# Kernel tuning notes

Hardware: AMD Instinct MI355X
Metric: run time of the kernel (lower is better)

The kernel has to match this reference:

```python
import jax
import jax.numpy as jnp
from jax import lax

D_MODEL = 1024
BATCH = 4
SEQ = 8192
DEPTH = 4


HEAD_DIM = 64
N_MIX_HEADS = D_MODEL // HEAD_DIM
HEADS_A = (3 * N_MIX_HEADS) // 8
HEADS_B = (3 * N_MIX_HEADS) // 8
HEADS_C = N_MIX_HEADS - HEADS_A - HEADS_B
Q_LORA = D_MODEL // 4
KV_LORA = D_MODEL // 8
QK_NOPE = HEAD_DIM
QK_ROPE = HEAD_DIM // 2
V_DIM_A = HEAD_DIM
DILATED_PAIRS = ((128, 1), (512, 4), (2048, 16))
GRID_W = 64
NA_ROWS = 8
NA_COLS = 16
NA_QCOLS = 16
NA_KCOLS = 2 * NA_COLS
D_FF = 4 * D_MODEL
ROPE_THETA = 10000.0
Q_BLOCK = 128
NORM_EPS = 1e-6
NEG_INF = -1e30

COLS_A = Q_LORA + KV_LORA + QK_ROPE
COLS_B = 3 * HEADS_B * HEAD_DIM
COLS_C = 3 * HEADS_C * HEAD_DIM
IN_COLS = COLS_A + COLS_B + COLS_C
WIDTH_A = HEADS_A * V_DIM_A
WIDTH_B = HEADS_B * HEAD_DIM
WIDTH_C = HEADS_C * HEAD_DIM
MIX_WIDTH = WIDTH_A + WIDTH_B + WIDTH_C


def rms_norm(x, g):
    xf = x.astype(jnp.float32)
    y = xf * lax.rsqrt(jnp.mean(xf * xf, axis=-1, keepdims=True) + NORM_EPS)
    return (y * g.astype(jnp.float32)).astype(x.dtype)


def rope(x, pos):
    half = x.shape[-1] // 2
    inv_freq = ROPE_THETA ** (-jnp.arange(half, dtype=jnp.float32) / half)
    ang = pos[:, None] * inv_freq[None, :]
    cos = jnp.cos(ang)[None, :, None, :]
    sin = jnp.sin(ang)[None, :, None, :]
    x1 = x[..., :half].astype(jnp.float32)
    x2 = x[..., half:].astype(jnp.float32)
    return jnp.concatenate([x1 * cos - x2 * sin, x1 * sin + x2 * cos], axis=-1).astype(x.dtype)


def dense_attention(q, k, v):
    b, s, h, dq = q.shape
    scale = dq ** -0.5
    qb = q.reshape(b, s // Q_BLOCK, Q_BLOCK, h, dq).transpose(1, 0, 2, 3, 4)

    def one_block(q_blk):
        sc = jnp.einsum('bqhd,bkhd->bhqk', q_blk, k, preferred_element_type=jnp.float32) * scale
        p = jax.nn.softmax(sc, axis=-1)
        return jnp.einsum('bhqk,bkhd->bqhd', p.astype(v.dtype), v)

    o = lax.map(one_block, qb)
    return o.transpose(1, 0, 2, 3, 4).reshape(b, s, h, v.shape[-1])


def banded_attention(q, k, v, half):
    bq, n, h, d = q.shape
    blk = half
    nb = -(-n // blk)
    n_pad = nb * blk
    qp = jnp.pad(q, ((0, 0), (0, n_pad - n), (0, 0), (0, 0))).reshape(bq, nb, blk, h, d)
    pad_kv = ((0, 0), (blk, n_pad - n + blk), (0, 0), (0, 0))
    kp = jnp.pad(k, pad_kv).reshape(bq, nb + 2, blk, h, d)
    vp = jnp.pad(v, pad_kv).reshape(bq, nb + 2, blk, h, d)
    kw = jnp.concatenate([kp[:, :-2], kp[:, 1:-1], kp[:, 2:]], axis=2)
    vw = jnp.concatenate([vp[:, :-2], vp[:, 1:-1], vp[:, 2:]], axis=2)
    q_idx = jnp.arange(n_pad).reshape(nb, blk)
    k_idx = jnp.arange(nb)[:, None] * blk - blk + jnp.arange(3 * blk)[None, :]
    mask = ((jnp.abs(q_idx[:, :, None] - k_idx[:, None, :]) <= half)
            & (k_idx[:, None, :] >= 0) & (k_idx[:, None, :] < n))
    sc = jnp.einsum('bnqhd,bnkhd->bnhqk', qp, kw, preferred_element_type=jnp.float32) * (d ** -0.5)
    sc = jnp.where(mask[None, :, None], sc, NEG_INF)
    m = jnp.max(sc, axis=-1, keepdims=True)
    p = jnp.exp(sc - m)
    den = jnp.sum(p, axis=-1)
    o = jnp.einsum('bnhqk,bnkhd->bnqhd', p.astype(v.dtype), vw).astype(jnp.float32)
    o = o / den.transpose(0, 1, 3, 2)[..., None]
    lse = (m[..., 0] + jnp.log(den)).transpose(0, 1, 3, 2)
    o = o.reshape(bq, n_pad, h, d)[:, :n]
    lse = lse.reshape(bq, n_pad, h)[:, :n]
    return o, lse


def dilated_sliding_attention(q, k, v):
    b, s, h, d = q.shape
    outs, lses = [], []
    for window, dil in DILATED_PAIRS:
        n = s // dil
        qc = q.reshape(b, n, dil, h, d).transpose(0, 2, 1, 3, 4).reshape(b * dil, n, h, d)
        kc = k.reshape(b, n, dil, h, d).transpose(0, 2, 1, 3, 4).reshape(b * dil, n, h, d)
        vc = v.reshape(b, n, dil, h, d).transpose(0, 2, 1, 3, 4).reshape(b * dil, n, h, d)
        o, lse = banded_attention(qc, kc, vc, window // (2 * dil))
        outs.append(o.reshape(b, dil, n, h, d).transpose(0, 2, 1, 3, 4).reshape(b, s, h, d))
        lses.append(lse.reshape(b, dil, n, h).transpose(0, 2, 1, 3).reshape(b, s, h))
    w = jax.nn.softmax(jnp.stack(lses, axis=-1), axis=-1)
    o = jnp.sum(jnp.stack(outs, axis=-1) * w[:, :, :, None, :], axis=-1)
    return o.astype(q.dtype)


def neighbourhood_attention(q, k, v, rpb):
    b, s, h, d = q.shape
    rows = s // GRID_W
    kr_win = min(NA_ROWS, rows)
    q_rows = kr_win
    k_rows = min(2 * kr_win, rows)
    nrb = -(-rows // q_rows)
    rows_pad = nrb * q_rows
    ncb = GRID_W // NA_QCOLS
    qg = jnp.pad(q.reshape(b, rows, GRID_W, h, d), ((0, 0), (0, rows_pad - rows), (0, 0), (0, 0), (0, 0)))
    qg = qg.reshape(b, nrb, q_rows, ncb, NA_QCOLS, h, d).transpose(0, 1, 3, 2, 4, 5, 6)
    r_q = jnp.arange(rows_pad).reshape(nrb, q_rows)
    r_start = jnp.clip(r_q - kr_win // 2, 0, rows - kr_win)
    c_q = jnp.arange(GRID_W).reshape(ncb, NA_QCOLS)
    c_start = jnp.clip(c_q - NA_COLS // 2, 0, GRID_W - NA_COLS)
    kr_idx = (jnp.clip(jnp.arange(nrb) * q_rows - kr_win // 2, 0, rows - k_rows)[:, None]
              + jnp.arange(k_rows)[None, :])
    kc_idx = (jnp.clip(jnp.arange(ncb) * NA_QCOLS - NA_COLS // 2, 0, GRID_W - NA_KCOLS)[:, None]
              + jnp.arange(NA_KCOLS)[None, :])
    kgrid = k.reshape(b, rows, GRID_W, h, d)
    vgrid = v.reshape(b, rows, GRID_W, h, d)
    ri = kr_idx[:, None, :, None]
    ci = kc_idx[None, :, None, :]
    kg = kgrid[:, ri, ci]
    vg = vgrid[:, ri, ci]
    row_ok = (kr_idx[:, None, :] >= r_start[:, :, None]) & (kr_idx[:, None, :] < r_start[:, :, None] + kr_win)
    col_ok = (kc_idx[:, None, :] >= c_start[:, :, None]) & (kc_idx[:, None, :] < c_start[:, :, None] + NA_COLS)
    dr = jnp.clip(kr_idx[:, None, :] - r_q[:, :, None], -(NA_ROWS - 1), NA_ROWS - 1) + (NA_ROWS - 1)
    dc = jnp.clip(kc_idx[:, None, :] - c_q[:, :, None], -(NA_COLS - 1), NA_COLS - 1) + (NA_COLS - 1)
    bias = rpb[:, dr[:, None, :, None, :, None], dc[None, :, None, :, None, :]]
    mask = row_ok[:, None, :, None, :, None] & col_ok[None, :, None, :, None, :]
    sc = jnp.einsum('bnmiphd,bnmjqhd->bnmhipjq', qg, kg, preferred_element_type=jnp.float32) * (d ** -0.5)
    sc = sc + bias.transpose(1, 2, 0, 3, 4, 5, 6).astype(jnp.float32)[None]
    sc = jnp.where(mask[:, :, None][None], sc, NEG_INF)
    shp = sc.shape
    p = jax.nn.softmax(sc.reshape(shp[:-2] + (k_rows * NA_KCOLS,)), axis=-1).reshape(shp)
    o = jnp.einsum('bnmhipjq,bnmjqhd->bnmiphd', p.astype(v.dtype), vg)
    o = o.transpose(0, 1, 3, 2, 4, 5, 6).reshape(b, rows_pad, GRID_W, h, d)[:, :rows]
    return o.reshape(b, s, h, d)


def setup_inputs(seed: int = 0) -> dict:
    key = jax.random.key(seed)
    ks = jax.random.split(key, 16)

    def normal(k, shape, scale):
        return jax.random.normal(k, shape, dtype=jnp.float32) * scale

    def gain(k, shape):
        return 1.0 + 0.02 * jax.random.normal(k, shape, dtype=jnp.float32)

    return {
        "x": normal(ks[0], (BATCH, SEQ, D_MODEL), 1.0),
        "g_mix": gain(ks[1], (DEPTH, D_MODEL)),
        "w_in": normal(ks[2], (DEPTH, D_MODEL, IN_COLS), D_MODEL ** -0.5),
        "q_norm": gain(ks[3], (DEPTH, Q_LORA)),
        "w_uq": normal(ks[4], (DEPTH, Q_LORA, HEADS_A * (QK_NOPE + QK_ROPE)), Q_LORA ** -0.5),
        "kv_norm": gain(ks[5], (DEPTH, KV_LORA)),
        "w_ukv": normal(ks[6], (DEPTH, KV_LORA, HEADS_A * (QK_NOPE + V_DIM_A)), KV_LORA ** -0.5),
        "rpb": normal(ks[7], (DEPTH, HEADS_C, 2 * NA_ROWS - 1, 2 * NA_COLS - 1), 0.1),
        "out_norm_a": gain(ks[8], (DEPTH, WIDTH_A)),
        "out_norm_b": gain(ks[9], (DEPTH, WIDTH_B)),
        "out_norm_c": gain(ks[10], (DEPTH, WIDTH_C)),
        "w_out": normal(ks[11], (DEPTH, MIX_WIDTH, D_MODEL), MIX_WIDTH ** -0.5),
        "g_mlp": gain(ks[12], (DEPTH, D_MODEL)),
        "w_mlp_in": normal(ks[13], (DEPTH, D_MODEL, D_FF), D_MODEL ** -0.5),
        "w_mlp_out": normal(ks[14], (DEPTH, D_FF, D_MODEL), D_FF ** -0.5),
        "g_final": gain(ks[15], (D_MODEL,)),
    }


def reference(x, g_mix, w_in, q_norm, w_uq, kv_norm, w_ukv, rpb, out_norm_a, out_norm_b, out_norm_c,
              w_out, g_mlp, w_mlp_in, w_mlp_out, g_final):
    b, s, _ = x.shape
    pos = jnp.arange(s, dtype=jnp.float32)
    for l in range(DEPTH):
        h = rms_norm(x, g_mix[l])
        proj = h @ w_in[l]
        p_a = proj[..., :COLS_A]
        p_b = proj[..., COLS_A:COLS_A + COLS_B]
        p_c = proj[..., COLS_A + COLS_B:]
        c_q = p_a[..., :Q_LORA]
        c_kv = p_a[..., Q_LORA:Q_LORA + KV_LORA]
        k_pe = p_a[..., Q_LORA + KV_LORA:]
        qa = (rms_norm(c_q, q_norm[l]) @ w_uq[l]).reshape(b, s, HEADS_A, QK_NOPE + QK_ROPE)
        kva = (rms_norm(c_kv, kv_norm[l]) @ w_ukv[l]).reshape(b, s, HEADS_A, QK_NOPE + V_DIM_A)
        k_pe = jnp.broadcast_to(rope(k_pe[:, :, None, :], pos), (b, s, HEADS_A, QK_ROPE))
        qa = jnp.concatenate([qa[..., :QK_NOPE], rope(qa[..., QK_NOPE:], pos)], axis=-1)
        ka = jnp.concatenate([kva[..., :QK_NOPE], k_pe], axis=-1)
        o_a = dense_attention(qa, ka, kva[..., QK_NOPE:])
        pb = p_b.reshape(b, s, 3, HEADS_B, HEAD_DIM)
        o_b = dilated_sliding_attention(rope(pb[:, :, 0], pos), rope(pb[:, :, 1], pos), pb[:, :, 2])
        pc = p_c.reshape(b, s, 3, HEADS_C, HEAD_DIM)
        o_c = neighbourhood_attention(pc[:, :, 0], pc[:, :, 1], pc[:, :, 2], rpb[l])
        mixed = jnp.concatenate([
            rms_norm(o_a.reshape(b, s, WIDTH_A), out_norm_a[l]),
            rms_norm(o_b.reshape(b, s, WIDTH_B), out_norm_b[l]),
            rms_norm(o_c.reshape(b, s, WIDTH_C), out_norm_c[l]),
        ], axis=-1)
        x = x + mixed @ w_out[l]
        h2 = rms_norm(x, g_mlp[l])
        x = x + jnp.square(jax.nn.relu(h2 @ w_mlp_in[l])) @ w_mlp_out[l]
    return rms_norm(x, g_final)
```

## Files before the change

### kernel.hip

```cpp
#include <hip/hip_runtime.h>
#include <hip/hip_cooperative_groups.h>
#include <cstdio>
#include <cmath>
#include <cstring>
namespace cg = cooperative_groups;

#ifndef ONE_LAUNCH
#define ONE_LAUNCH 1
#endif

#define DI __device__ __forceinline__
typedef unsigned short bf16_t;
typedef short bf16x8 __attribute__((ext_vector_type(8)));
typedef short s16x4 __attribute__((ext_vector_type(4)));
typedef float f32x16 __attribute__((ext_vector_type(16)));
typedef float f32x2 __attribute__((ext_vector_type(2)));
typedef float f32x4 __attribute__((ext_vector_type(4)));
typedef __bf16 bf2_t __attribute__((ext_vector_type(2)));
typedef unsigned u32x4 __attribute__((ext_vector_type(4)));
typedef unsigned u32x2 __attribute__((ext_vector_type(2)));
typedef __attribute__((address_space(3))) s16x4 lds_s16x4;

constexpr int SEQ = 8192, NB = 4, NTOK = NB * SEQ, DM = 1024, NLAYER = 4;
constexpr int N_IN_PAD = 2560, N_UQ_PAD = 768, N_UKV = 768, DFF = 4096;
constexpr int NTHR = 512;

constexpr size_t SZ_XB = (size_t)NTOK * DM * 2;
constexpr size_t SZ_WIN = (size_t)N_IN_PAD * 1024 * 2, SZ_WUQ = (size_t)N_UQ_PAD * 256 * 2, SZ_WUKV = (size_t)N_UKV * 128 * 2,
                 SZ_WOUT = (size_t)1024 * 1024 * 2, SZ_W1 = (size_t)DFF * 1024 * 2, SZ_W2 = (size_t)1024 * DFF * 2;
constexpr size_t LW_WIN = 0, LW_WUQ = LW_WIN + SZ_WIN, LW_WUKV = LW_WUQ + SZ_WUQ, LW_WOUT = LW_WUKV + SZ_WUKV, LW_W1 = LW_WOUT + SZ_WOUT,
                 LW_W2 = LW_W1 + SZ_W1, LW_SIZE = LW_W2 + SZ_W2;
constexpr size_t OFF_XB = 0, OFF_W = OFF_XB + SZ_XB, OFF_TAB = OFF_W + NLAYER * LW_SIZE;
constexpr size_t OFF_COS32 = OFF_TAB, OFF_SIN32 = OFF_COS32 + (size_t)SEQ * 32 * 4, OFF_COS16 = OFF_SIN32 + (size_t)SEQ * 32 * 4,
                 OFF_SIN16 = OFF_COS16 + (size_t)SEQ * 16 * 4, OFF_ATT = OFF_SIN16 + (size_t)SEQ * 16 * 4;
constexpr size_t SZ_T384 = (size_t)NTOK * 384 * 2, SZ_QA = (size_t)NB * 6 * SEQ * 96 * 2, SZ_H6 = (size_t)NB * 6 * SEQ * 64 * 2,
                 SZ_H4 = (size_t)NB * 4 * SEQ * 64 * 2;
constexpr size_t OFF_CQKV = OFF_ATT;
constexpr size_t OFF_OA = OFF_CQKV;
constexpr size_t OFF_QA = OFF_CQKV + SZ_T384, OFF_KA = OFF_QA + SZ_QA, OFF_VA = OFF_KA + SZ_QA;
constexpr size_t OFF_QB = OFF_VA + SZ_H6, OFF_KB = OFF_QB + SZ_H6, OFF_VB = OFF_KB + SZ_H6;
constexpr size_t OFF_QC = OFF_VB + SZ_H6, OFF_KC = OFF_QC + SZ_H4, OFF_VC = OFF_KC + SZ_H4;
constexpr size_t OFF_OB = OFF_VC + SZ_H4, OFF_LSEB = OFF_OB + 3 * SZ_T384, OFF_OC = OFF_LSEB + (size_t)3 * NTOK * 6 * 4;
constexpr size_t OFF_SSQ = OFF_OC + (size_t)NTOK * 256 * 2;
constexpr size_t OFF_PX1 = OFF_SSQ, OFF_PX2 = OFF_PX1 + (size_t)NTOK * 16 * 4, OFF_PQ = OFF_PX2 + (size_t)NTOK * 16 * 4, OFF_PKV = OFF_PQ + (size_t)NTOK * 4 * 4;
constexpr size_t OFF_END = OFF_PKV + (size_t)NTOK * 2 * 4;
constexpr size_t OFF_MIXED = OFF_QA;
constexpr size_t OFF_HID = OFF_ATT;
static_assert(OFF_HID + (size_t)NTOK * DFF * 2 <= OFF_SSQ, "hid fits");
static_assert(OFF_MIXED + (size_t)NTOK * DM * 2 <= OFF_VA, "mixed fits");

struct Params {
  const float *x, *g_mix, *w_in, *q_norm, *w_uq, *kv_norm, *w_ukv, *rpb, *on_a, *on_b, *on_c, *w_out, *g_mlp, *w_mlp_in, *w_mlp_out, *g_final;
  float* out; char* ws;
  float qscaleA, qscaleB;
};
__shared__ __attribute__((aligned(1024))) char g_smem[131072];
#define NI __device__ __forceinline__
DI const Params& kparams() { return *(const Params*)__builtin_amdgcn_kernarg_segment_ptr(); }

DI unsigned cvtpk(float lo, float hi) { f32x2 v = {lo, hi}; bf2_t b = __builtin_convertvector(v, bf2_t); return __builtin_bit_cast(unsigned, b); }
DI bf16_t f2bf(float x) { return (bf16_t)(cvtpk(x, 0.f) & 0xffffu); }
DI float bf2f(unsigned h) { return __uint_as_float(h << 16); }
DI int crow(int i, int h) { return (i & 3) + 8 * (i >> 2) + 4 * h; }
#define MFMA32(a, b, c) __builtin_amdgcn_mfma_f32_32x32x16_bf16((a), (b), (c), 0, 0, 0)
DI float fdot2bf(unsigned a, float c) { bf2_t v = __builtin_bit_cast(bf2_t, a); return __builtin_amdgcn_fdot2_f32_bf16(v, v, c, false); }
DI float swap_max(float v) { auto rr = __builtin_amdgcn_permlane32_swap(__float_as_uint(v), __float_as_uint(v), false, false); return fmaxf(__uint_as_float(rr[0]), __uint_as_float(rr[1])); }
DI float swap_sum(float v) { auto rr = __builtin_amdgcn_permlane32_swap(__float_as_uint(v), __float_as_uint(v), false, false); return __uint_as_float(rr[0]) + __uint_as_float(rr[1]); }

constexpr int ATT_LDS = 24576;
#define FOR_TILES(NN, MT, NT, BODY) { const bool xm_ = gridDim.x == 256; const int st_ = xm_ ? (bid >> 3) : bid, sp_ = xm_ ? 32 : (int)gridDim.x, cn_ = xm_ ? 16 * (NN) : (NTOK / 256) * (NN); \
  for (int j_ = st_; j_ < cn_; j_ += sp_) { int MT = j_ / (NN); const int NT = j_ - MT * (NN); if (xm_) MT += (bid & 7) * 16; BODY } }
DI int otid() { int t = threadIdx.x; asm volatile("" : "+v"(t)); return t; }
DI int obid() { int t = blockIdx.x; asm volatile("" : "+s"(t)); return t; }

template <int NSLOT, class Epi>
DI void gemm_tile(const bf16_t* __restrict__ A, int lda, const bf16_t* __restrict__ Bt, int ldb, int K, int m0, int n0, const Epi& epi, const int tid, const float* pin) {
  const int lane = tid & 63, w = tid >> 6, wm = w >> 2, wn = w & 3, r32 = lane & 31, hi = lane >> 5;
  char* smem = g_smem;
  const int lrow = lane >> 3;
  const int c0 = (lane & 7) ^ (lane >> 4), c1 = (lane & 7) ^ ((lane >> 4) | 4);
  const char* Ab = (const char*)(A + (size_t)m0 * lda);
  const char* Bb = (const char*)(Bt + (size_t)n0 * ldb);
  const unsigned oa0 = (unsigned)(((w * 32 + lrow) * lda + c0 * 8) * 2), oa1 = (unsigned)(((w * 32 + lrow) * lda + c1 * 8) * 2);
  const unsigned ob0 = (unsigned)(((w * 32 + lrow) * ldb + c0 * 8) * 2), ob1 = (unsigned)(((w * 32 + lrow) * ldb + c1 * 8) * 2);
  const int dma_off = (w * 32) * 128 + lane * 16;
  f32x16 acc[4][2];
#pragma unroll
  for (int mi = 0; mi < 4; ++mi)
#pragma unroll
    for (int nj = 0; nj < 2; ++nj)
#pragma unroll
      for (int i = 0; i < 16; ++i) acc[mi][nj][i] = 0.f;
  const int nk = K >> 6;
  const int sw = (r32 >> 1) & 7, sh = sw >> 1, lo16 = 16 * (hi ^ (sw & 1));
  const int a_off = (wm * 128 + r32) * 128 + lo16;
  const int b_off = 32768 + (wn * 64 + r32) * 128 + lo16;
  __syncthreads();
  {
    char* sa = smem + dma_off;
#pragma unroll
    for (int j = 0; j < 4; ++j) {
      __builtin_amdgcn_global_load_lds((const unsigned*)(Ab + (size_t)(j * 8 * lda) * 2 + ((j & 1) ? oa1 : oa0)), (unsigned*)(sa + j * 1024), 16, 0, 0);
      __builtin_amdgcn_global_load_lds((const unsigned*)(Bb + (size_t)(j * 8 * ldb) * 2 + ((j & 1) ? ob1 : ob0)), (unsigned*)(sa + 32768 + j * 1024), 16, 0, 0);
    }
  }
  for (int kt = 0; kt < nk; ++kt) {
    __syncthreads();
    if (kt + 1 < nk) {
      char* sa = smem + ((kt + 1) & 1) * 65536 + dma_off;
      const int k0 = (kt + 1) * 64;
#pragma unroll
      for (int j = 0; j < 4; ++j) {
        __builtin_amdgcn_global_load_lds((const unsigned*)(Ab + (size_t)(j * 8 * lda + k0) * 2 + ((j & 1) ? oa1 : oa0)), (unsigned*)(sa + j * 1024), 16, 0, 0);
        __builtin_amdgcn_global_load_lds((const unsigned*)(Bb + (size_t)(j * 8 * ldb + k0) * 2 + ((j & 1) ? ob1 : ob0)), (unsigned*)(sa + 32768 + j * 1024), 16, 0, 0);
      }
    }
    const char* sb = smem + (kt & 1) * 65536;
#pragma unroll
    for (int ks = 0; ks < 4; ++ks) {
      const int koff = 32 * (ks ^ sh);
      bf16x8 af[4], bfr[2];
#pragma unroll
      for (int mi = 0; mi < 4; ++mi) af[mi] = *(const bf16x8*)(sb + a_off + mi * 4096 + koff);
#pragma unroll
      for (int nj = 0; nj < 2; ++nj) bfr[nj] = *(const bf16x8*)(sb + b_off + nj * 4096 + koff);
#pragma unroll
      for (int mi = 0; mi < 4; ++mi)
#pragma unroll
        for (int nj = 0; nj < 2; ++nj) acc[mi][nj] = MFMA32(af[mi], bfr[nj], acc[mi][nj]);
    }
  }
  float* rstd_s = (float*)smem;
  if (NSLOT > 0) {
    __syncthreads();
    if (tid < 256) {
      const float* pr = pin + (size_t)(m0 + tid) * NSLOT;
      float sacc = 0.f;
      if (NSLOT >= 4) {
#pragma unroll
        for (int q = 0; q < NSLOT / 4; ++q) { const f32x4 v = *(const f32x4*)(pr + 4 * q); sacc += (v[0] + v[1]) + (v[2] + v[3]); }
      } else {
#pragma unroll
        for (int q = 0; q < NSLOT; ++q) sacc += pr[q];
      }
      rstd_s[tid] = rsqrtf(sacc / (float)K + 1e-6f);
    }
    __syncthreads();
  }
  int lane2 = lane, w2 = w; asm volatile("" : "+v"(lane2), "+v"(w2));
  epi(acc, m0, (w2 >> 2) * 128, n0 + (w2 & 3) * 64, lane2, rstd_s);
}
DI void row_ssq_put(float v, float* dst, int lane) {
  v += __shfl_xor(v, 1); v += __shfl_xor(v, 2); v += __shfl_xor(v, 4); v += __shfl_xor(v, 8); v += __shfl_xor(v, 16);
  if ((lane & 31) == 0) *dst = v;
}

struct EpiG1 {
  bf16_t *cqkv, *KA, *qB, *qC; const float *cos32, *sin32, *cos16, *sin16; float qs; float *pq, *pkv;
  DI void operator()(f32x16 (&acc)[4][2], int m0, int lr0, int col0, int lane, const float* rstd_s) const {
    const int c = lane & 31, h = lane >> 5, cb = col0 >> 6;
    if (cb >= 37) return;
#define G1_ROW const int lr = lr0 + mi * 32 + crow(i, h), tok = m0 + lr, b = tok >> 13, s = tok & 8191; (void)b; (void)s; \
               const float rs = rstd_s[lr]; float v0 = acc[mi][0][i] * rs, v1 = acc[mi][1][i] * rs;
    if (cb < 6) {
#pragma unroll
      for (int mi = 0; mi < 4; ++mi)
#pragma unroll
        for (int i = 0; i < 16; ++i) {
        if ((i & 3) == 0) __builtin_amdgcn_sched_barrier(0);
          G1_ROW
          bf16_t* d = cqkv + (size_t)tok * 384 + cb * 64 + c; d[0] = f2bf(v0); d[32] = f2bf(v1);
          row_ssq_put(v0 * v0 + v1 * v1, cb < 4 ? pq + (size_t)tok * 4 + cb : pkv + (size_t)tok * 2 + (cb - 4), lane);
        }
    } else if (cb == 6) {
#pragma unroll
      for (int mi = 0; mi < 4; ++mi)
#pragma unroll
        for (int i = 0; i < 16; ++i) {
        if ((i & 3) == 0) __builtin_amdgcn_sched_barrier(0);
          G1_ROW
          if (c < 16) {
            const float cs = cos16[s * 16 + c], sn = sin16[s * 16 + c];
            const bf16_t o1 = f2bf(v0 * cs - v1 * sn), o2 = f2bf(v0 * sn + v1 * cs);
#pragma unroll
            for (int hd = 0; hd < 6; ++hd) { bf16_t* d = KA + ((size_t)(b * 6 + hd) * SEQ + s) * 96 + 64 + c; d[0] = o1; d[16] = o2; }
          }
        }
    } else if (cb < 25) {
      const int idx = cb - 7, which = idx / 6, hd = idx - which * 6;
      bf16_t* base = qB + (size_t)which * (SZ_H6 / 2) + (size_t)hd * SEQ * 64 + c;
      const float sc = which == 0 ? qs : 1.f;
      if (which < 2) {
#pragma unroll
        for (int mi = 0; mi < 4; ++mi)
#pragma unroll
          for (int i = 0; i < 16; ++i) {
        if ((i & 3) == 0) __builtin_amdgcn_sched_barrier(0);
            G1_ROW
            const float cs = cos32[s * 32 + c] * sc, sn = sin32[s * 32 + c] * sc;
            bf16_t* d = base + ((size_t)(b * 6) * SEQ + s) * 64;
            d[0] = f2bf(v0 * cs - v1 * sn); d[32] = f2bf(v0 * sn + v1 * cs);
          }
      } else {
#pragma unroll
        for (int mi = 0; mi < 4; ++mi)
#pragma unroll
          for (int i = 0; i < 16; ++i) {
        if ((i & 3) == 0) __builtin_amdgcn_sched_barrier(0);
            G1_ROW
            bf16_t* d = base + ((size_t)(b * 6) * SEQ + s) * 64;
            d[0] = f2bf(v0); d[32] = f2bf(v1);
          }
      }
    } else {
      const int idx = cb - 25, which = idx >> 2, hd = idx & 3;
      bf16_t* base = qC + (size_t)which * (SZ_H4 / 2) + (size_t)hd * SEQ * 64 + c;
      const float sc = which == 0 ? qs : 1.f;
#pragma unroll
      for (int mi = 0; mi < 4; ++mi)
#pragma unroll
        for (int i = 0; i < 16; ++i) {
        if ((i & 3) == 0) __builtin_amdgcn_sched_barrier(0);
// ... 71 lines not shown
    for (int mi = 0; mi < 4; ++mi)
#pragma unroll
      for (int i = 0; i < 16; ++i) {
        if ((i & 3) == 0) __builtin_amdgcn_sched_barrier(0);
        const int lr = lr0 + mi * 32 + crow(i, h);
        const float rs = rstd_s[lr];
        const float v0 = fmaxf(acc[mi][0][i] * rs, 0.f), v1 = fmaxf(acc[mi][1][i] * rs, 0.f);
        bf16_t* d = hid + (size_t)(m0 + lr) * DFF + col0 + c; d[0] = f2bf(v0 * v0); d[32] = f2bf(v1 * v1);
      }
  }
};

struct AttnItem {
  const bf16_t *Q, *K, *V;
  int q0;
  int n0, dil, res, N;
  int nrb, ncb, kr0, kc0;
  bf16_t* out; int ldo;
  float* lse;
  const float* rpb;
};

template <int DQ, int MODE>
DI void attn_block(const AttnItem& it, char* smem, const int tid) {
  constexpr int CPR = DQ / 8, KST = DQ * 2 + 16, KCH = (64 * CPR) / 256, NT = MODE == 0 ? SEQ / 64 : MODE == 1 ? 4 : 8;
  const int lane = tid & 63, w = tid >> 6, r32 = lane & 31, hi = lane >> 5;
  char* Ks = smem; char* Vs = smem + 64 * KST; float* bias_s = (float*)(smem + 64 * KST + 8192);
  const int qi = w * 32 + r32;
  int qpos;
  if (MODE == 0) qpos = it.q0 + qi;
  else if (MODE == 1) qpos = (it.n0 + qi) * it.dil + it.res;
  else qpos = (8 * it.nrb + (qi >> 4)) * 64 + 16 * it.ncb + (qi & 15);
  __syncthreads();
  if (MODE == 2) { for (int i = tid; i < 465; i += 256) bias_s[i] = it.rpb[i] * 1.4426950408889634f; }
  bf16x8 qr[DQ / 16];
#pragma unroll
  for (int d0 = 0; d0 < DQ / 16; ++d0) qr[d0] = *(const bf16x8*)(it.Q + (size_t)qpos * DQ + d0 * 16 + hi * 8);
  f32x16 o[2];
#pragma unroll
  for (int i = 0; i < 16; ++i) { o[0][i] = 0.f; o[1][i] = 0.f; }
  float m_run = -1e30f, l_run = 0.f;
  u32x4 rk[KCH], rv[2];
  auto kpos = [&](int t, int row) -> int {
    if (MODE == 0) return t * 64 + row;
    if (MODE == 1) { int n = it.n0 - 64 + 64 * t + row; n = n < 0 ? 0 : (n > it.N - 1 ? it.N - 1 : n); return n * it.dil + it.res; }
    return (it.kr0 + 2 * t + (row >> 5)) * 64 + it.kc0 + (row & 31);
  };
  auto load = [&](int t) {
#pragma unroll
    for (int i = 0; i < KCH; ++i) { const int c = tid + 256 * i, row = c / CPR, kc = c - row * CPR; rk[i] = *(const u32x4*)(it.K + (size_t)kpos(t, row) * DQ + kc * 8); }
#pragma unroll
    for (int i = 0; i < 2; ++i) { const int c = tid + 256 * i, row = c >> 3, kc = c & 7; rv[i] = *(const u32x4*)(it.V + (size_t)kpos(t, row) * 64 + kc * 8); }
  };
  const int vrd = ((lane >> 5) * 4 + ((lane & 15) >> 2)) * 64 + ((lane >> 4) & 1) * 32 + (lane & 3) * 8;
  load(0);
  for (int t = 0; t < NT; ++t) {
    __syncthreads();
#pragma unroll
    for (int i = 0; i < KCH; ++i) { const int c = tid + 256 * i, row = c / CPR, kc = c - row * CPR; *(u32x4*)(Ks + row * KST + kc * 16) = rk[i]; }
#pragma unroll
    for (int i = 0; i < 2; ++i) { const int c = tid + 256 * i, row = c >> 3, kc = c & 7; *(u32x4*)(Vs + (kc >> 2) * 4096 + row * 64 + (kc & 3) * 16) = rv[i]; }
    __syncthreads();
    if (t + 1 < NT) load(t + 1);
    bool skip = false;
    if (MODE == 1) skip = (w < 2) ? (t == 3) : (t == 0);
    if (MODE == 2) {
      const int rq_lo = 8 * it.nrb + 2 * w, rq_hi = rq_lo + 1;
      const int rs_lo = min(max(rq_lo - 4, 0), 120), rs_hi = min(max(rq_hi - 4, 0), 120) + 7;
      const int kr = it.kr0 + 2 * t;
      skip = (kr + 1 < rs_lo) || (kr > rs_hi);
    }
    if (skip) continue;
    f32x16 p0, p1;
#pragma unroll
    for (int i = 0; i < 16; ++i) { p0[i] = 0.f; p1[i] = 0.f; }
#pragma unroll
    for (int d0 = 0; d0 < DQ / 16; ++d0) {
      const bf16x8 k0 = *(const bf16x8*)(Ks + r32 * KST + d0 * 32 + hi * 16);
      const bf16x8 k1 = *(const bf16x8*)(Ks + (32 + r32) * KST + d0 * 32 + hi * 16);
      p0 = MFMA32(k0, qr[d0], p0); p1 = MFMA32(k1, qr[d0], p1);
    }
    if (MODE == 1) {
      const int nq = it.n0 + qi, kb = it.n0 - 64 + 64 * t;
#pragma unroll
      for (int i = 0; i < 16; ++i) {
        const int nk = kb + crow(i, hi), nk2 = nk + 32;
        const int d1 = nq - nk, d2 = nq - nk2;
        const bool ok1 = (d1 <= 64) && (d1 >= -64) && (nk >= 0) && (nk < it.N);
        const bool ok2 = (d2 <= 64) && (d2 >= -64) && (nk2 >= 0) && (nk2 < it.N);
        p0[i] = ok1 ? p0[i] : -INFINITY; p1[i] = ok2 ? p1[i] : -INFINITY;
      }
    }
    if (MODE == 2) {
      const int rq = 8 * it.nrb + (qi >> 4), cq = 16 * it.ncb + (qi & 15);
      const int rs_ = min(max(rq - 4, 0), 120), cs_ = min(max(cq - 8, 0), 48);
      const int kr = it.kr0 + 2 * t;
      const bool okr0 = (kr >= rs_) && (kr < rs_ + 8), okr1 = (kr + 1 >= rs_) && (kr + 1 < rs_ + 8);
      const int bi0 = (kr - rq + 7) * 31 - cq + 15;
#pragma unroll
      for (int i = 0; i < 16; ++i) {
        const int kc = it.kc0 + crow(i, hi);
        const bool okc = (kc >= cs_) && (kc < cs_ + 16);
        const bool ok0 = okc && okr0, ok1 = okc && okr1;
        const float b0 = bias_s[ok0 ? bi0 + kc : 0], b1 = bias_s[ok1 ? bi0 + 31 + kc : 0];
        p0[i] = ok0 ? p0[i] + b0 : -INFINITY; p1[i] = ok1 ? p1[i] + b1 : -INFINITY;
      }
    }
    float pmax = p0[0];
#pragma unroll
    for (int i = 1; i < 16; ++i) pmax = fmaxf(pmax, p0[i]);
#pragma unroll
    for (int i = 0; i < 16; ++i) pmax = fmaxf(pmax, p1[i]);
    pmax = swap_max(pmax);
    const float mn = fmaxf(m_run, pmax);
    const float alpha = __builtin_amdgcn_exp2f(m_run - mn);
    m_run = mn;
    float ps = 0.f;
#pragma unroll
    for (int i = 0; i < 16; ++i) { p0[i] = __builtin_amdgcn_exp2f(p0[i] - mn); ps += p0[i]; }
#pragma unroll
    for (int i = 0; i < 16; ++i) { p1[i] = __builtin_amdgcn_exp2f(p1[i] - mn); ps += p1[i]; }
    ps = swap_sum(ps);
    l_run = l_run * alpha + ps;
#pragma unroll
    for (int i = 0; i < 16; ++i) { o[0][i] *= alpha; o[1][i] *= alpha; }
    bf16x8 pb[4];
#pragma unroll
    for (int s = 0; s < 2; ++s) {
      u32x4 a = {cvtpk(p0[8 * s], p0[8 * s + 1]), cvtpk(p0[8 * s + 2], p0[8 * s + 3]), cvtpk(p0[8 * s + 4], p0[8 * s + 5]), cvtpk(p0[8 * s + 6], p0[8 * s + 7])};
      u32x4 b = {cvtpk(p1[8 * s], p1[8 * s + 1]), cvtpk(p1[8 * s + 2], p1[8 * s + 3]), cvtpk(p1[8 * s + 4], p1[8 * s + 5]), cvtpk(p1[8 * s + 6], p1[8 * s + 7])};
      pb[s] = __builtin_bit_cast(bf16x8, a); pb[2 + s] = __builtin_bit_cast(bf16x8, b);
    }
#pragma unroll
    for (int db = 0; db < 2; ++db)
#pragma unroll
      for (int s = 0; s < 4; ++s) {
        const s16x4 lo = __builtin_amdgcn_ds_read_tr16_b64_v4i16((lds_s16x4*)(Vs + db * 4096 + (16 * s) * 64 + vrd));
        const s16x4 hh = __builtin_amdgcn_ds_read_tr16_b64_v4i16((lds_s16x4*)(Vs + db * 4096 + (16 * s + 8) * 64 + vrd));
        const bf16x8 a = {lo[0], lo[1], lo[2], lo[3], hh[0], hh[1], hh[2], hh[3]};
        o[db] = MFMA32(a, pb[s], o[db]);
      }
  }
  const float inv = 1.f / l_run;
  const int bq = qpos;
  bf16_t* orow = it.out + (size_t)bq * it.ldo;
#pragma unroll
  for (int db = 0; db < 2; ++db)
#pragma unroll
    for (int g = 0; g < 4; ++g) {
      u32x2 v = {cvtpk(o[db][4 * g] * inv, o[db][4 * g + 1] * inv), cvtpk(o[db][4 * g + 2] * inv, o[db][4 * g + 3] * inv)};
      *(u32x2*)(orow + db * 32 + 8 * g + 4 * hi) = v;
    }
  if (MODE == 1) { if (hi == 0) it.lse[(size_t)bq * 6] = m_run + __builtin_amdgcn_logf(l_run); }
}

DI float wave_sum(float v) {
  v += __shfl_xor(v, 32); v += __shfl_xor(v, 16); v += __shfl_xor(v, 8); v += __shfl_xor(v, 4); v += __shfl_xor(v, 2); v += __shfl_xor(v, 1); return v;
}
DI float gain_of(const Params& p, int kind, int l, int k) {
  switch (kind) {
    case 0: return p.g_mix[l * 1024 + k];
    case 1: return p.q_norm[l * 256 + k];
    case 2: return p.kv_norm[l * 128 + k];
    case 3: return k < 384 ? p.on_a[l * 384 + k] : (k < 768 ? p.on_b[l * 384 + k - 384] : p.on_c[l * 256 + k - 768]);
    case 4: return p.g_mlp[l * 1024 + k];
    default: return 1.f;
  }
}
DI int map_col(int kind, int n) {
  if (kind == 0) {
    if (n < 384) return n;
    if (n < 448) { const int wv = n - 384, c = wv & 31, sub = wv >> 5; return c < 16 ? 384 + sub * 16 + c : -1; }
    if (n < 1600) return 416 + (n - 448);
    if (n < 2368) return 1568 + (n - 1600);
    return -1;
  }
  if (kind == 1) {
    if (n < 384) return (n >> 6) * 96 + (n & 63);
    if (n < 576) { const int wv = n - 384, g = wv >> 6, wi = wv & 63, sub = wi >> 5, c = wi & 31, hd = 2 * g + (c >> 4), fi = c & 15; return hd * 96 + 64 + sub * 16 + fi; }
    return -1;
  }
  return n;
}
DI void wtile(const Params& p, const float* src, int Nsrc, bf16_t* dst, int K, int kt, int nt, int kind, int l, char* smem, const int tid) {
  float* tile = (float*)smem;
  const int lane = tid & 63, wv = tid >> 6;
  __syncthreads();
  const int n = nt * 64 + lane, sc = map_col(kind, n);
#pragma unroll 4
  for (int r = 0; r < 8; ++r) {
    const int kl = r * 8 + wv, k = kt * 64 + kl;
    float v = 0.f;
    if (sc >= 0) v = src[(size_t)k * Nsrc + sc] * gain_of(p, kind, l, k);
    tile[kl * 65 + lane] = v;
  }
  __syncthreads();
#pragma unroll 4
  for (int r = 0; r < 8; ++r) {
    const int nl = r * 8 + wv;
    dst[(size_t)(nt * 64 + nl) * K + kt * 64 + lane] = f2bf(tile[lane * 65 + nl]);
  }
}

NI void phase_prep() {
  const Params& p = kparams(); char* smem = g_smem; const int tid = otid(), bid = obid();
  char* ws = p.ws;
  constexpr int T_WIN = (N_IN_PAD / 64) * 16, T_WUQ = (N_UQ_PAD / 64) * 4, T_WUKV = (N_UKV / 64) * 2, T_WOUT = 16 * 16, T_W1 = 64 * 16, T_W2 = 16 * 64;
  constexpr int T_L = T_WIN + T_WUQ + T_WUKV + T_WOUT + T_W1 + T_W2;
  for (int j = bid; j < NLAYER * T_L; j += gridDim.x) {
    const int l = j / T_L; int r = j - l * T_L;
    char* lw = ws + OFF_W + (size_t)l * LW_SIZE;
    if (r < T_WIN) { wtile(p, p.w_in + (size_t)l * 1024 * 2336, 2336, (bf16_t*)(lw + LW_WIN), 1024, r & 15, r >> 4, 0, l, smem, tid); continue; }
    r -= T_WIN;
    if (r < T_WUQ) { wtile(p, p.w_uq + (size_t)l * 256 * 576, 576, (bf16_t*)(lw + LW_WUQ), 256, r & 3, r >> 2, 1, l, smem, tid); continue; }
    r -= T_WUQ;
    if (r < T_WUKV) { wtile(p, p.w_ukv + (size_t)l * 128 * 768, 768, (bf16_t*)(lw + LW_WUKV), 128, r & 1, r >> 1, 2, l, smem, tid); continue; }
    r -= T_WUKV;
    if (r < T_WOUT) { wtile(p, p.w_out + (size_t)l * 1024 * 1024, 1024, (bf16_t*)(lw + LW_WOUT), 1024, r & 15, r >> 4, 3, l, smem, tid); continue; }
    r -= T_WOUT;
    if (r < T_W1) { wtile(p, p.w_mlp_in + (size_t)l * 1024 * 4096, 4096, (bf16_t*)(lw + LW_W1), 1024, r & 15, r >> 4, 4, l, smem, tid); continue; }
    r -= T_W1;
    wtile(p, p.w_mlp_out + (size_t)l * 4096 * 1024, 1024, (bf16_t*)(lw + LW_W2), 4096, r & 63, r >> 6, 5, l, smem, tid);
  }
  const size_t gtid = (size_t)bid * NTHR + tid, gsz = (size_t)gridDim.x * NTHR;
  bf16_t* xb = (bf16_t*)(ws + OFF_XB);
  {
    const int lane = tid & 63, gw = bid * (NTHR / 64) + (tid >> 6), nw = gridDim.x * (NTHR / 64);
    float* px1 = (float*)(ws + OFF_PX1);
    for (int row = gw; row < NTOK; row += nw) {
      float ss = 0.f;
#pragma unroll
      for (int j = 0; j < 4; ++j) {
        const f32x4 a = *(const f32x4*)(p.x + (size_t)row * DM + j * 256 + lane * 4);
        ss += a[0] * a[0] + a[1] * a[1] + a[2] * a[2] + a[3] * a[3];
        u32x2 o = {cvtpk(a[0], a[1]), cvtpk(a[2], a[3])};
        *(u32x2*)(xb + (size_t)row * DM + j * 256 + lane * 4) = o;
      }
      ss = wave_sum(ss);
      if (lane < 16) px1[(size_t)row * 16 + lane] = lane == 0 ? ss : 0.f;
    }
  }
  float* c32 = (float*)(ws + OFF_COS32); float* s32 = (float*)(ws + OFF_SIN32); float* c16 = (float*)(ws + OFF_COS16); float* s16 = (float*)(ws + OFF_SIN16);
  for (size_t i = gtid; i < (size_t)SEQ * 48; i += gsz) {
    int pos, fi; float invf; float *cd, *sd;
    if (i < (size_t)SEQ * 32) { pos = (int)(i >> 5); fi = (int)(i & 31); invf = __builtin_amdgcn_exp2f(-(float)fi * (13.287712379549449f / 32.f)); cd = c32 + i; sd = s32 + i; }
    else { const size_t j = i - (size_t)SEQ * 32; pos = (int)(j >> 4); fi = (int)(j & 15); invf = __builtin_amdgcn_exp2f(-(float)fi * (13.287712379549449f / 16.f)); cd = c16 + j; sd = s16 + j; }
    const float ang = (float)pos * invf;
    const double rev = (double)ang * 0.15915494309189535;
    const float fr = (float)(rev - rint(rev));
    *cd = __builtin_amdgcn_cosf(fr); *sd = __builtin_amdgcn_sinf(fr);
  }
}

NI void phase_g1(int l_) {
  const Params& p = kparams(); char* smem = g_smem; const int l = __builtin_amdgcn_readfirstlane(l_); const int tid = otid(), bid = obid(); (void)tid; (void)bid;
  char* ws = p.ws;
  EpiG1 e;
  e.cqkv = (bf16_t*)(ws + OFF_CQKV); e.KA = (bf16_t*)(ws + OFF_KA); e.qB = (bf16_t*)(ws + OFF_QB); e.qC = (bf16_t*)(ws + OFF_QC);
  e.cos32 = (const float*)(ws + OFF_COS32); e.sin32 = (const float*)(ws + OFF_SIN32); e.cos16 = (const float*)(ws + OFF_COS16); e.sin16 = (const float*)(ws + OFF_SIN16);
  e.qs = p.qscaleB; e.pq = (float*)(ws + OFF_PQ); e.pkv = (float*)(ws + OFF_PKV);
  const bf16_t* A = (const bf16_t*)(ws + OFF_XB);
  const bf16_t* Bt = (const bf16_t*)(ws + OFF_W + (size_t)l * LW_SIZE + LW_WIN);
  constexpr int NNT = N_IN_PAD / 256;
  FOR_TILES(NNT, mt, nt, gemm_tile<16>(A, 1024, Bt, 1024, 1024, mt * 256, nt * 256, e, tid, (const float*)(ws + OFF_PX1));)
}
NI void phase_g2(int l_) {
  const Params& p = kparams(); char* smem = g_smem; const int l = __builtin_amdgcn_readfirstlane(l_); const int tid = otid(), bid = obid(); (void)tid; (void)bid;
  char* ws = p.ws;
  const bf16_t* A = (const bf16_t*)(ws + OFF_CQKV);
  EpiUQ eq; eq.QA = (bf16_t*)(ws + OFF_QA); eq.cos16 = (const float*)(ws + OFF_COS16); eq.sin16 = (const float*)(ws + OFF_SIN16); eq.qs = p.qscaleA;
  EpiUKV ek; ek.KA = (bf16_t*)(ws + OFF_KA); ek.VA = (bf16_t*)(ws + OFF_VA);
  const bf16_t* Wq = (const bf16_t*)(ws + OFF_W + (size_t)l * LW_SIZE + LW_WUQ);
  const bf16_t* Wkv = (const bf16_t*)(ws + OFF_W + (size_t)l * LW_SIZE + LW_WUKV);
  FOR_TILES(3, mt, nt, gemm_tile<4>(A, 384, Wq, 256, 256, mt * 256, nt * 256, eq, tid, (const float*)(ws + OFF_PQ));)
  FOR_TILES(3, mt, nt, gemm_tile<2>(A + 256, 384, Wkv, 128, 128, mt * 256, nt * 256, ek, tid, (const float*)(ws + OFF_PKV));)
}
NI void phase_attn(int l_) {
  const Params& p = kparams(); char* smem = g_smem; const int l = __builtin_amdgcn_readfirstlane(l_); const int tid = otid(), bid = obid(); (void)tid; (void)bid;
  char* ws = p.ws;
  constexpr int NA = 1536, NBI = 4608, NC = 1024;
  const int grp = tid >> 8, t256 = tid & 255; char* gsm = smem + grp * ATT_LDS;
  for (int i0 = bid * 2; i0 < NA; i0 += gridDim.x * 2) {
    AttnItem it{};
    const int i = i0 + grp, xcd = (i >> 1) & 7, j = ((i >> 4) << 1) | (i & 1);
    const int bh = (j >> 6) * 8 + xcd, qb = j & 63, b = bh / 6, h = bh - b * 6;
    it.Q = (const bf16_t*)(ws + OFF_QA) + (size_t)bh * SEQ * 96; it.K = (const bf16_t*)(ws + OFF_KA) + (size_t)bh * SEQ * 96; it.V = (const bf16_t*)(ws + OFF_VA) + (size_t)bh * SEQ * 64;
    it.q0 = qb * 128; it.out = (bf16_t*)(ws + OFF_OA) + (size_t)b * SEQ * 384 + h * 64; it.ldo = 384;
    attn_block<96, 0>(it, gsm, t256);
  }
  for (int i0 = bid * 2; i0 < NBI; i0 += gridDim.x * 2) {
    AttnItem it{};
    const int i = i0 + grp, xcd = (i >> 1) & 7, j = ((i >> 4) << 1) | (i & 1);
    const int g = (j >> 6) * 8 + xcd, c = j & 63, br = g / 24, bh = g - br * 24, b = bh / 6, h = bh - b * 6;
    const int dil = br == 0 ? 1 : (br == 1 ? 4 : 16), cpr = 64 / dil;
    it.Q = (const bf16_t*)(ws + OFF_QB) + (size_t)bh * SEQ * 64; it.K = (const bf16_t*)(ws + OFF_KB) + (size_t)bh * SEQ * 64; it.V = (const bf16_t*)(ws + OFF_VB) + (size_t)bh * SEQ * 64;
    it.dil = dil; it.res = c / cpr; it.n0 = (c - it.res * cpr) * 128; it.N = SEQ / dil;
    it.out = (bf16_t*)(ws + OFF_OB) + (size_t)br * NTOK * 384 + (size_t)b * SEQ * 384 + h * 64; it.ldo = 384;
    it.lse = (float*)(ws + OFF_LSEB) + (size_t)br * NTOK * 6 + (size_t)b * SEQ * 6 + h;
    attn_block<64, 1>(it, gsm, t256);
  }
  for (int i0 = bid * 2; i0 < NC; i0 += gridDim.x * 2) {
    AttnItem it{};
    const int i = i0 + grp, xcd = (i >> 1) & 7, j = ((i >> 4) << 1) | (i & 1);
    const int bh = (j >> 6) * 8 + xcd, blk = j & 63, b = bh >> 2, h = bh & 3;
    it.Q = (const bf16_t*)(ws + OFF_QC) + (size_t)bh * SEQ * 64; it.K = (const bf16_t*)(ws + OFF_KC) + (size_t)bh * SEQ * 64; it.V = (const bf16_t*)(ws + OFF_VC) + (size_t)bh * SEQ * 64;
    it.nrb = blk >> 2; it.ncb = blk & 3;
    it.kr0 = min(max(8 * it.nrb - 4, 0), 112); it.kc0 = min(max(16 * it.ncb - 8, 0), 32);
    it.out = (bf16_t*)(ws + OFF_OC) + (size_t)b * SEQ * 256 + h * 64; it.ldo = 256;
    it.rpb = p.rpb + ((size_t)l * 4 + h) * 465;
    attn_block<64, 2>(it, gsm, t256);
  }
}
NI void phase_mix() {
  const Params& p = kparams(); const int tid = otid(), bid = obid();
  char* ws = p.ws;
  const int lane = tid & 63, gw = bid * (NTHR / 64) + (tid >> 6), nw = gridDim.x * (NTHR / 64);
  const bf16_t* oA = (const bf16_t*)(ws + OFF_OA); const bf16_t* oB = (const bf16_t*)(ws + OFF_OB); const bf16_t* oC = (const bf16_t*)(ws + OFF_OC);
  const float* lse = (const float*)(ws + OFF_LSEB);
  bf16_t* mixed = (bf16_t*)(ws + OFF_MIXED);
  for (int tok = gw; tok < NTOK; tok += nw) {
    float v[16];
    if (lane < 24 || lane >= 48) {
      const bf16_t* src = lane < 24 ? oA + (size_t)tok * 384 + lane * 16 : oC + (size_t)tok * 256 + (lane - 48) * 16;
      const u32x4 a = *(const u32x4*)src, b = *(const u32x4*)(src + 8);
#pragma unroll
      for (int j = 0; j < 4; ++j) { v[2 * j] = bf2f(a[j] & 0xffffu); v[2 * j + 1] = bf2f(a[j] >> 16); v[8 + 2 * j] = bf2f(b[j] & 0xffffu); v[8 + 2 * j + 1] = bf2f(b[j] >> 16); }
    } else {
      const int col = (lane - 24) * 16, hd = col >> 6;
      const float l0 = lse[(size_t)tok * 6 + hd], l1 = lse[(size_t)NTOK * 6 + (size_t)tok * 6 + hd], l2 = lse[(size_t)2 * NTOK * 6 + (size_t)tok * 6 + hd];
      const float mx = fmaxf(l0, fmaxf(l1, l2));
      float w0 = __builtin_amdgcn_exp2f(l0 - mx), w1 = __builtin_amdgcn_exp2f(l1 - mx), w2 = __builtin_amdgcn_exp2f(l2 - mx);
      const float wi = 1.f / (w0 + w1 + w2); w0 *= wi; w1 *= wi; w2 *= wi;
#pragma unroll
      for (int j = 0; j < 16; ++j) v[j] = 0.f;
#pragma unroll
      for (int br = 0; br < 3; ++br) {
        const float wb = br == 0 ? w0 : (br == 1 ? w1 : w2);
        const bf16_t* src = oB + (size_t)br * NTOK * 384 + (size_t)tok * 384 + col;
        const u32x4 a = *(const u32x4*)src, b = *(const u32x4*)(src + 8);
#pragma unroll
        for (int j = 0; j < 4; ++j) { v[2 * j] += wb * bf2f(a[j] & 0xffffu); v[2 * j + 1] += wb * bf2f(a[j] >> 16); v[8 + 2 * j] += wb * bf2f(b[j] & 0xffffu); v[8 + 2 * j + 1] += wb * bf2f(b[j] >> 16); }
      }
    }
    float ss = 0.f;
#pragma unroll
    for (int j = 0; j < 16; ++j) ss += v[j] * v[j];
    const float sa = wave_sum(lane < 24 ? ss : 0.f), sb = wave_sum((lane >= 24 && lane < 48) ? ss : 0.f), sc = wave_sum(lane >= 48 ? ss : 0.f);
    const float rs = lane < 24 ? rsqrtf(sa * (1.f / 384.f) + 1e-6f) : (lane < 48 ? rsqrtf(sb * (1.f / 384.f) + 1e-6f) : rsqrtf(sc * (1.f / 256.f) + 1e-6f));
    u32x4 oa, ob;
#pragma unroll
    for (int j = 0; j < 4; ++j) { oa[j] = cvtpk(v[2 * j] * rs, v[2 * j + 1] * rs); ob[j] = cvtpk(v[8 + 2 * j] * rs, v[8 + 2 * j + 1] * rs); }
    bf16_t* dst = mixed + (size_t)tok * 1024 + lane * 16;
    *(u32x4*)dst = oa; *(u32x4*)(dst + 8) = ob;
  }
}
NI void phase_wout(int l_) {
  const Params& p = kparams(); char* smem = g_smem; const int l = __builtin_amdgcn_readfirstlane(l_); const int tid = otid(), bid = obid(); (void)tid; (void)bid;
  char* ws = p.ws;
  EpiRes e; e.xold = (l == 0) ? p.x : p.out; e.xf = p.out; e.xb = (bf16_t*)(ws + OFF_XB); e.pout = (float*)(ws + OFF_PX2);
  const bf16_t* A = (const bf16_t*)(ws + OFF_MIXED);
  const bf16_t* Bt = (const bf16_t*)(ws + OFF_W + (size_t)l * LW_SIZE + LW_WOUT);
  FOR_TILES(4, mt, nt, gemm_tile<0>(A, 1024, Bt, 1024, 1024, mt * 256, nt * 256, e, tid, nullptr);)
}
NI void phase_mlp1(int l_) {
  const Params& p = kparams(); char* smem = g_smem; const int l = __builtin_amdgcn_readfirstlane(l_); const int tid = otid(), bid = obid(); (void)tid; (void)bid;
  char* ws = p.ws;
  EpiMlp1 e; e.hid = (bf16_t*)(ws + OFF_HID);
  const bf16_t* A = (const bf16_t*)(ws + OFF_XB);
  const bf16_t* Bt = (const bf16_t*)(ws + OFF_W + (size_t)l * LW_SIZE + LW_W1);
  FOR_TILES(16, mt, nt, gemm_tile<16>(A, 1024, Bt, 1024, 1024, mt * 256, nt * 256, e, tid, (const float*)(ws + OFF_PX2));)
}
NI void phase_mlp2(int l_) {
  const Params& p = kparams(); char* smem = g_smem; const int l = __builtin_amdgcn_readfirstlane(l_); const int tid = otid(), bid = obid(); (void)tid; (void)bid;
  char* ws = p.ws;
  EpiRes e; e.xold = p.out; e.xf = p.out; e.xb = (bf16_t*)(ws + OFF_XB); e.pout = (float*)(ws + OFF_PX1);
  const bf16_t* A = (const bf16_t*)(ws + OFF_HID);
  const bf16_t* Bt = (const bf16_t*)(ws + OFF_W + (size_t)l * LW_SIZE + LW_W2);
  FOR_TILES(4, mt, nt, gemm_tile<0>(A, DFF, Bt, DFF, DFF, mt * 256, nt * 256, e, tid, nullptr);)
}
NI void phase_final() {
  const Params& p = kparams(); const int tid = otid(), bid = obid();
  const int lane = tid & 63, gw = bid * (NTHR / 64) + (tid >> 6), nw = gridDim.x * (NTHR / 64);
  for (int tok = gw; tok < NTOK; tok += nw) {
    float* row = p.out + (size_t)tok * DM;
    f32x4 v[4]; float ss = 0.f;
#pragma unroll
    for (int j = 0; j < 4; ++j) { v[j] = *(const f32x4*)(row + j * 256 + lane * 4); ss += v[j][0] * v[j][0] + v[j][1] * v[j][1] + v[j][2] * v[j][2] + v[j][3] * v[j][3]; }
    ss = wave_sum(ss);
    const float rs = rsqrtf(ss * (1.f / 1024.f) + 1e-6f);
#pragma unroll
    for (int j = 0; j < 4; ++j) { const f32x4 g = *(const f32x4*)(p.g_final + j * 256 + lane * 4); f32x4 o = {v[j][0] * rs * g[0], v[j][1] * rs * g[1], v[j][2] * rs * g[2], v[j][3] * rs * g[3]}; *(f32x4*)(row + j * 256 + lane * 4) = o; }
  }
}

constexpr int NPHASE = 2 + 7 * NLAYER;
DI void run_phase(int ph) {
  if (ph == 0) { phase_prep(); return; }
  if (ph == NPHASE - 1) { phase_final(); return; }
  const int l = (ph - 1) / 7, st = (ph - 1) - l * 7;
  switch (st) {
    case 0: phase_g1(l); break;
    case 1: phase_g2(l); break;
    case 2: phase_attn(l); break;
    case 3: phase_mix(); break;
    case 4: phase_wout(l); break;
    case 5: phase_mlp1(l); break;
    default: phase_mlp2(l); break;
  }
}

__global__ void __launch_bounds__(512) mega(Params p, int ph_lo, int ph_hi) {
  cg::grid_group grid = cg::this_grid();
  for (int ph = ph_lo; ph < ph_hi; ++ph) {
    run_phase(ph);
    if (ph + 1 < ph_hi) grid.sync();
  }
}

extern "C" void kernel_launch(void* const* d_in, const int* in_sizes, int n_in, void* d_out, int out_size, void* d_ws, size_t ws_size, hipStream_t stream) {
  static int grid_blocks = 0;
  if (!grid_blocks) {
    int dev = 0, cus = 0, per_cu = 0;
    (void)hipGetDevice(&dev);
    (void)hipDeviceGetAttribute(&cus, hipDeviceAttributeMultiprocessorCount, dev);
    (void)hipOccupancyMaxActiveBlocksPerMultiprocessor(&per_cu, mega, NTHR, 0);
    if (per_cu > 1) per_cu = 1;
    grid_blocks = cus * per_cu;
    if (ws_size < OFF_END) fprintf(stderr, "kernel_launch: workspace too small: %zu < %zu\n", ws_size, (size_t)OFF_END);
  }
  Params p;
  memset(&p, 0, sizeof(p));
  p.x = (const float*)d_in[0]; p.g_mix = (const float*)d_in[1]; p.w_in = (const float*)d_in[2]; p.q_norm = (const float*)d_in[3];
  p.w_uq = (const float*)d_in[4]; p.kv_norm = (const float*)d_in[5]; p.w_ukv = (const float*)d_in[6]; p.rpb = (const float*)d_in[7];
  p.on_a = (const float*)d_in[8]; p.on_b = (const float*)d_in[9]; p.on_c = (const float*)d_in[10]; p.w_out = (const float*)d_in[11];
  p.g_mlp = (const float*)d_in[12]; p.w_mlp_in = (const float*)d_in[13]; p.w_mlp_out = (const float*)d_in[14]; p.g_final = (const float*)d_in[15];
  p.out = (float*)d_out; p.ws = (char*)d_ws;
  p.qscaleA = (float)(1.4426950408889634 / std::sqrt(96.0));
  p.qscaleB = (float)(1.4426950408889634 * 0.125);
#if ONE_LAUNCH
  int lo = 0, hi = NPHASE;
  void* args[] = {&p, &lo, &hi};
// ... 7 lines not shown
```

Baseline: 9.975 ms.

## Add skewed double-buffered dense attention kernel for MLA branch

Replaces the generic attention block for the dense MLA heads with a dedicated routine. It prefetches K/V tiles two steps ahead into registers and double-buffers them in LDS. It also offsets the two 256-thread groups in a block by one barrier, so one group's softmax overlaps the other's MFMA work. LDS per group grows to fit the two stages, which may lower occupancy, and the barrier skew depends on both groups running matching trip counts.

```diff
diff --git a/kernel.hip b/kernel.hip
--- a/kernel.hip
+++ b/kernel.hip
@@ -67,7 +67,7 @@
 DI float swap_max(float v) { auto rr = __builtin_amdgcn_permlane32_swap(__float_as_uint(v), __float_as_uint(v), false, false); return fmaxf(__uint_as_float(rr[0]), __uint_as_float(rr[1])); }
 DI float swap_sum(float v) { auto rr = __builtin_amdgcn_permlane32_swap(__float_as_uint(v), __float_as_uint(v), false, false); return __uint_as_float(rr[0]) + __uint_as_float(rr[1]); }
 
-constexpr int ATT_LDS = 24576;
+constexpr int ATT_LDS = 45056;
 #define FOR_TILES(NN, MT, NT, BODY) { const bool xm_ = gridDim.x == 256; const int st_ = xm_ ? (bid >> 3) : bid, sp_ = xm_ ? 32 : (int)gridDim.x, cn_ = xm_ ? 16 * (NN) : (NTOK / 256) * (NN); \
   for (int j_ = st_; j_ < cn_; j_ += sp_) { int MT = j_ / (NN); const int NT = j_ - MT * (NN); if (xm_) MT += (bid & 7) * 16; BODY } }
 DI int otid() { int t = threadIdx.x; asm volatile("" : "+v"(t)); return t; }
@@ -445,6 +445,103 @@
       *(u32x2*)(orow + db * 32 + 8 * g + 4 * hi) = v;
     }
   if (MODE == 1) { if (hi == 0) it.lse[(size_t)bq * 6] = m_run + __builtin_amdgcn_logf(l_run); }
+}
+
+DI void attn_dense_skew(const bf16_t* __restrict__ Q, const bf16_t* __restrict__ K, const bf16_t* __restrict__ V, int q0, bf16_t* __restrict__ out,
+                        char* smem, const int tid, const int grp) {
+  constexpr int DQ = 96, CPR = 12, KST = 208, NT = SEQ / 64, STG = 64 * KST + 8192;
+  const int lane = tid & 63, w = tid >> 6, r32 = lane & 31, hi = lane >> 5;
+  const int qpos = q0 + w * 32 + r32;
+  bf16x8 qr[DQ / 16];
+#pragma unroll
+  for (int d0 = 0; d0 < DQ / 16; ++d0) qr[d0] = *(const bf16x8*)(Q + (size_t)qpos * DQ + d0 * 16 + hi * 8);
+  f32x16 o[2];
+#pragma unroll
+  for (int i = 0; i < 16; ++i) { o[0][i] = 0.f; o[1][i] = 0.f; }
+  float m_run = -1e30f, l_run = 0.f;
+  u32x4 rk[3], rv[2];
+  auto load = [&](int t) {
+#pragma unroll
+    for (int i = 0; i < 3; ++i) { const int c = tid + 256 * i, row = c / CPR, kc = c - row * CPR; rk[i] = *(const u32x4*)(K + (size_t)(t * 64 + row) * DQ + kc * 8); }
+#pragma unroll
+    for (int i = 0; i < 2; ++i) { const int c = tid + 256 * i, row = c >> 3, kc = c & 7; rv[i] = *(const u32x4*)(V + (size_t)(t * 64 + row) * 64 + kc * 8); }
+  };
+  auto store = [&](int b) {
+    char* Ks = smem + b * STG; char* Vs = Ks + 64 * KST;
+#pragma unroll
+    for (int i = 0; i < 3; ++i) { const int c = tid + 256 * i, row = c / CPR, kc = c - row * CPR; *(u32x4*)(Ks + row * KST + kc * 16) = rk[i]; }
+#pragma unroll
+    for (int i = 0; i < 2; ++i) { const int c = tid + 256 * i, row = c >> 3, kc = c & 7; *(u32x4*)(Vs + (kc >> 2) * 4096 + row * 64 + (kc & 3) * 16) = rv[i]; }
+  };
+  const int vrd = ((lane >> 5) * 4 + ((lane & 15) >> 2)) * 64 + ((lane >> 4) & 1) * 32 + (lane & 3) * 8;
+  __syncthreads();
+  load(0); store(0); load(1);
+  __syncthreads();
+  if (grp == 1) __syncthreads();
+  for (int t = 0; t < NT; ++t) {
+    const char* Ks = smem + (t & 1) * STG; const char* Vs = Ks + 64 * KST;
+    if (t + 1 < NT) store((t + 1) & 1);
+    if (t + 2 < NT) load(t + 2);
+    f32x16 p0, p1;
+#pragma unroll
+    for (int i = 0; i < 16; ++i) { p0[i] = 0.f; p1[i] = 0.f; }
+#pragma unroll
+    for (int d0 = 0; d0 < DQ / 16; ++d0) {
+      const bf16x8 k0 = *(const bf16x8*)(Ks + r32 * KST + d0 * 32 + hi * 16);
+      const bf16x8 k1 = *(const bf16x8*)(Ks + (32 + r32) * KST + d0 * 32 + hi * 16);
+      p0 = MFMA32(k0, qr[d0], p0); p1 = MFMA32(k1, qr[d0], p1);
+    }
+    asm volatile("" : "+v"(p0), "+v"(p1));
+    __syncthreads();
+    asm volatile("" : "+v"(p0), "+v"(p1));
+    float pmax = p0[0];
+#pragma unroll
+    for (int i = 1; i < 16; ++i) pmax = fmaxf(pmax, p0[i]);
+#pragma unroll
+    for (int i = 0; i < 16; ++i) pmax = fmaxf(pmax, p1[i]);
+    pmax = swap_max(pmax);
+    const float mn = fmaxf(m_run, pmax);
+    const float alpha = __builtin_amdgcn_exp2f(m_run - mn);
+    m_run = mn;
+    float ps = 0.f;
+#pragma unroll
+    for (int i = 0; i < 16; ++i) { p0[i] = __builtin_amdgcn_exp2f(p0[i] - mn); ps += p0[i]; }
+#pragma unroll
+    for (int i = 0; i < 16; ++i) { p1[i] = __builtin_amdgcn_exp2f(p1[i] - mn); ps += p1[i]; }
+    ps = swap_sum(ps);
+    l_run = l_run * alpha + ps;
+#pragma unroll
+    for (int i = 0; i < 16; ++i) { o[0][i] *= alpha; o[1][i] *= alpha; }
+    bf16x8 pb[4];
+#pragma unroll
+    for (int s = 0; s < 2; ++s) {
+      u32x4 a = {cvtpk(p0[8 * s], p0[8 * s + 1]), cvtpk(p0[8 * s + 2], p0[8 * s + 3]), cvtpk(p0[8 * s + 4], p0[8 * s + 5]), cvtpk(p0[8 * s + 6], p0[8 * s + 7])};
+      u32x4 b = {cvtpk(p1[8 * s], p1[8 * s + 1]), cvtpk(p1[8 * s + 2], p1[8 * s + 3]), cvtpk(p1[8 * s + 4], p1[8 * s + 5]), cvtpk(p1[8 * s + 6], p1[8 * s + 7])};
+      pb[s] = __builtin_bit_cast(bf16x8, a); pb[2 + s] = __builtin_bit_cast(bf16x8, b);
+    }
+#pragma unroll
+    for (int db = 0; db < 2; ++db)
+#pragma unroll
+      for (int s = 0; s < 4; ++s) {
+        const s16x4 lo = __builtin_amdgcn_ds_read_tr16_b64_v4i16((lds_s16x4*)(Vs + db * 4096 + (16 * s) * 64 + vrd));
+        const s16x4 hh = __builtin_amdgcn_ds_read_tr16_b64_v4i16((lds_s16x4*)(Vs + db * 4096 + (16 * s + 8) * 64 + vrd));
+        const bf16x8 a = {lo[0], lo[1], lo[2], lo[3], hh[0], hh[1], hh[2], hh[3]};
+        o[db] = MFMA32(a, pb[s], o[db]);
+      }
+    asm volatile("" : "+v"(o[0]), "+v"(o[1]));
+    __syncthreads();
+    asm volatile("" : "+v"(o[0]), "+v"(o[1]));
+  }
+  if (grp == 0) __syncthreads();
+  const float inv = 1.f / l_run;
+  bf16_t* orow = out + (size_t)qpos * 384;
+#pragma unroll
+  for (int db = 0; db < 2; ++db)
+#pragma unroll
+    for (int g = 0; g < 4; ++g) {
+      u32x2 v = {cvtpk(o[db][4 * g] * inv, o[db][4 * g + 1] * inv), cvtpk(o[db][4 * g + 2] * inv, o[db][4 * g + 3] * inv)};
+      *(u32x2*)(orow + db * 32 + 8 * g + 4 * hi) = v;
+    }
 }
 
 DI float wave_sum(float v) {
@@ -574,12 +671,10 @@
   constexpr int NA = 1536, NBI = 4608, NC = 1024;
   const int grp = tid >> 8, t256 = tid & 255; char* gsm = smem + grp * ATT_LDS;
   for (int i0 = bid * 2; i0 < NA; i0 += gridDim.x * 2) {
-    AttnItem it{};
     const int i = i0 + grp, xcd = (i >> 1) & 7, j = ((i >> 4) << 1) | (i & 1);
     const int bh = (j >> 6) * 8 + xcd, qb = j & 63, b = bh / 6, h = bh - b * 6;
-    it.Q = (const bf16_t*)(ws + OFF_QA) + (size_t)bh * SEQ * 96; it.K = (const bf16_t*)(ws + OFF_KA) + (size_t)bh * SEQ * 96; it.V = (const bf16_t*)(ws + OFF_VA) + (size_t)bh * SEQ * 64;
-    it.q0 = qb * 128; it.out = (bf16_t*)(ws + OFF_OA) + (size_t)b * SEQ * 384 + h * 64; it.ldo = 384;
-    attn_block<96, 0>(it, gsm, t256);
+    attn_dense_skew((const bf16_t*)(ws + OFF_QA) + (size_t)bh * SEQ * 96, (const bf16_t*)(ws + OFF_KA) + (size_t)bh * SEQ * 96, (const bf16_t*)(ws + OFF_VA) + (size_t)bh * SEQ * 64,
+                    qb * 128, (bf16_t*)(ws + OFF_OA) + (size_t)b * SEQ * 384 + h * 64, gsm, t256, grp);
   }
   for (int i0 = bid * 2; i0 < NBI; i0 += gridDim.x * 2) {
     AttnItem it{};
```

Measured after the change: 9.669 ms. 1.03x faster.
